# Kernel tuning notes

Hardware: AMD Instinct MI355X
Metric: run time of the kernel (lower is better)

## Reference

```python
"""Hybrid decoder layer (Hymba-style parallel head groups).

Per layer i (pre-RMSNorm everywhere, plain residual adds):
  h = h + 1/2 * SwiGLU_1(RMSNorm(h))                       macaron half-step FFN
  u = RMSNorm(h); z = u @ W_in (one combined projection, columns partitioned)
    mLSTM group : 4 heads, causal depthwise conv + SiLU on q/k, exponential input gate,
                  sigmoid forget gate, stabilised matrix memory in chunkwise-parallel form,
                  per-head RMSNorm, sigmoid output gate
    FoX group   : 8 heads, softmax attention with logit[t,s] += sum_{s<j<=t} log f_j,
                  swept in 128-query blocks over the causal key prefix, per-head RMSNorm
  h = h + concat(mLSTM heads, FoX heads) @ W_out
  h = h + 1/2 * SwiGLU_2(RMSNorm(h))                       macaron half-step FFN
  h = h + sigmoid(RMSNorm(h) @ W_g) * RMSNorm(p[i] @ W_p)  gated per-layer embedding
out = RMSNorm(h)

Inputs:  x (BATCH, SEQ, D_MODEL) f32, p (DEPTH, BATCH, SEQ, D_PLE) f32, per-layer weights
         stacked on a leading DEPTH axis.
Output:  (BATCH, SEQ, D_MODEL).
"""
import jax, jax.numpy as jnp
from jax import lax
import numpy as np

D_MODEL = 1024
BATCH = 8
SEQ = 4096
DEPTH = 1

D_PLE = 256
D_FF = 2816
NH_M = 4
DV_M = D_MODEL // 8
DK_M = DV_M // 2
CHUNK_M = 64
CONV_W = 4
NH_F = 8
DH_F = D_MODEL // 16
Q_BLOCK = 128
D_MIX = NH_M * DV_M + NH_F * DH_F
IN_SIZES = (2 * NH_M * DK_M, NH_M * DV_M, NH_M * DV_M, 2 * NH_M,
            NH_F * DH_F, NH_F * DH_F, NH_F * DH_F, NH_F)
N_IN = sum(IN_SIZES)
EPS = 1e-6
MLSTM_F_BIAS = 3.0
FOX_F_BIAS = 2.0


def rmsnorm(x, g):
    xf = x.astype(jnp.float32)
    y = xf * lax.rsqrt(jnp.mean(xf * xf, axis=-1, keepdims=True) + EPS)
    return (y * g.astype(jnp.float32)).astype(x.dtype)


def swiglu(x, w_gate, w_up, w_down):
    return (jax.nn.silu(x @ w_gate) * (x @ w_up)) @ w_down


def causal_depthwise_conv(x, w):
    return lax.conv_general_dilated(
        x, w[:, None, :].astype(x.dtype), window_strides=(1,),
        padding=[(w.shape[0] - 1, 0)], dimension_numbers=("NWC", "WIO", "NWC"),
        feature_group_count=x.shape[-1])


def head_rmsnorm(t, g):
    B, S, NH, DH = t.shape
    return rmsnorm(t, g.reshape(NH, DH)).reshape(B, S, NH * DH)


def mlstm_chunkwise(q, k, v, i_pre, f_pre):
    """Stabilised mLSTM, chunkwise-parallel. q,k (B,NH,S,DK), v (B,NH,S,DV), i_pre,f_pre (B,NH,S), f32.
    Recurrent meaning: C_t = f_t C_{t-1} + i_t k_t v_t^T, n_t = f_t n_{t-1} + i_t k_t,
    h_t = (q_t C_t) / max(|q_t . n_t|, 1), i_t = exp(i_pre), f_t = sigmoid(f_pre).
    """
    B, NH, S, DK = q.shape
    DV = v.shape[-1]
    L = CHUNK_M
    NC = S // L
    q = q.reshape(B, NH, NC, L, DK) * DK ** -0.5
    k = k.reshape(B, NH, NC, L, DK)
    v = v.reshape(B, NH, NC, L, DV)
    log_i = i_pre.reshape(B, NH, NC, L)
    log_f = jax.nn.log_sigmoid(f_pre).reshape(B, NH, NC, L)
    b = jnp.cumsum(log_f, axis=-1)
    g = b[..., -1]
    a = g[..., None] - b + log_i

    def step(carry, xs):
        C, n, m = carry
        k_c, v_c, a_c, g_c = xs
        m_new = jnp.maximum(g_c + m, jnp.max(a_c, axis=-1))
        decay = jnp.exp(g_c + m - m_new)
        w = jnp.exp(a_c - m_new[..., None])
        C_new = decay[..., None, None] * C + jnp.einsum("bhl,bhld,bhle->bhde", w, k_c, v_c)
        n_new = decay[..., None] * n + jnp.einsum("bhl,bhld->bhd", w, k_c)
        return (C_new, n_new, m_new), (C, n, m)

    init = (jnp.zeros((B, NH, DK, DV), jnp.float32), jnp.zeros((B, NH, DK), jnp.float32),
            jnp.zeros((B, NH), jnp.float32))
    xs = (jnp.moveaxis(k, 2, 0), jnp.moveaxis(v, 2, 0), jnp.moveaxis(a, 2, 0), jnp.moveaxis(g, 2, 0))
    _, (C_prev, n_prev, m_prev) = lax.scan(step, init, xs)
    C_prev = jnp.moveaxis(C_prev, 0, 2)
    n_prev = jnp.moveaxis(n_prev, 0, 2)
    m_prev = jnp.moveaxis(m_prev, 0, 2)

    inter = b + m_prev[..., None]
    causal = jnp.tril(jnp.ones((L, L), dtype=bool))
    D = jnp.where(causal, b[..., :, None] - b[..., None, :] + log_i[..., None, :], -jnp.inf)
    m_t = jnp.maximum(inter, jnp.max(D, axis=-1))
    w_inter = jnp.exp(inter - m_t)
    P = jnp.exp(D - m_t[..., None]) * jnp.einsum("bhcld,bhcsd->bhcls", q, k)
    num = (w_inter[..., None] * jnp.einsum("bhcld,bhcde->bhcle", q, C_prev)
           + jnp.einsum("bhcls,bhcse->bhcle", P, v))
    den = w_inter * jnp.einsum("bhcld,bhcd->bhcl", q, n_prev) + jnp.sum(P, axis=-1)
    h = num / jnp.maximum(jnp.abs(den), jnp.exp(-m_t))[..., None]
    return h.reshape(B, NH, S, DV)


def forgetting_attention(q, k, v, f_pre):
    """FoX: q,k,v (B,H,S,DH), f_pre (B,H,S). logit[t,s] = q_t.k_s/sqrt(d) + c_t - c_s, c = cumsum log f."""
    S = q.shape[2]
    scale = q.shape[-1] ** -0.5
    c = jnp.cumsum(jax.nn.log_sigmoid(f_pre.astype(jnp.float32)), axis=-1)
    outs = []
    for blk in range(S // Q_BLOCK):
        q0, q1 = blk * Q_BLOCK, (blk + 1) * Q_BLOCK
        logits = jnp.einsum("bhqd,bhkd->bhqk", q[:, :, q0:q1], k[:, :, :q1]).astype(jnp.float32) * scale
        logits = logits + c[:, :, q0:q1, None] - c[:, :, None, :q1]
        mask = (q0 + jnp.arange(Q_BLOCK))[:, None] >= jnp.arange(q1)[None, :]
        probs = jax.nn.softmax(jnp.where(mask, logits, -jnp.inf), axis=-1).astype(v.dtype)
        outs.append(jnp.einsum("bhqk,bhkd->bhqd", probs, v[:, :, :q1]))
    return jnp.concatenate(outs, axis=2)


def setup_inputs(seed: int = 0) -> dict:
    key = jax.random.key(seed)
    ks = jax.random.split(key, 24)
    f32 = jnp.float32

    def nrm(k, shape, fan_in):
        return jax.random.normal(k, shape, f32) * fan_in ** -0.5

    def gain(k, n):
        return 1.0 + 0.02 * jax.random.normal(k, (DEPTH, n), f32)

    b_gates = jnp.concatenate(
        [0.1 * jax.random.normal(ks[9], (DEPTH, NH_M), f32),
         MLSTM_F_BIAS + 0.1 * jax.random.normal(ks[10], (DEPTH, NH_M), f32)], axis=-1)
    return {
        "x": jax.random.normal(ks[0], (BATCH, SEQ, D_MODEL), f32),
        "p": jax.random.normal(ks[1], (DEPTH, BATCH, SEQ, D_PLE), f32),
        "ffn1_norm": gain(ks[2], D_MODEL),
        "ffn1_w_gate": nrm(ks[3], (DEPTH, D_MODEL, D_FF), D_MODEL),
        "ffn1_w_up": nrm(ks[4], (DEPTH, D_MODEL, D_FF), D_MODEL),
        "ffn1_w_down": nrm(ks[5], (DEPTH, D_FF, D_MODEL), D_FF),
        "mix_norm": gain(ks[6], D_MODEL),
        "w_in": nrm(ks[7], (DEPTH, D_MODEL, N_IN), D_MODEL),
        "conv_qk": nrm(ks[8], (DEPTH, CONV_W, 2 * NH_M * DK_M), CONV_W),
        "b_mlstm_gates": b_gates,
        "b_fox_f": FOX_F_BIAS + 0.1 * jax.random.normal(ks[11], (DEPTH, NH_F), f32),
        "mlstm_out_norm": gain(ks[12], NH_M * DV_M),
        "fox_out_norm": gain(ks[13], NH_F * DH_F),
        "w_out": nrm(ks[14], (DEPTH, D_MIX, D_MODEL), D_MIX),
        "ffn2_norm": gain(ks[15], D_MODEL),
        "ffn2_w_gate": nrm(ks[16], (DEPTH, D_MODEL, D_FF), D_MODEL),
        "ffn2_w_up": nrm(ks[17], (DEPTH, D_MODEL, D_FF), D_MODEL),
        "ffn2_w_down": nrm(ks[18], (DEPTH, D_FF, D_MODEL), D_FF),
        "ple_gate_norm": gain(ks[19], D_MODEL),
        "w_ple_gate": nrm(ks[20], (DEPTH, D_MODEL, D_MODEL), D_MODEL),
        "w_ple_proj": nrm(ks[21], (DEPTH, D_PLE, D_MODEL), D_PLE),
        "ple_proj_norm": gain(ks[22], D_MODEL),
        "final_norm": 1.0 + 0.02 * jax.random.normal(ks[23], (D_MODEL,), f32),
    }


def reference(x, p, ffn1_norm, ffn1_w_gate, ffn1_w_up, ffn1_w_down, mix_norm, w_in, conv_qk,
              b_mlstm_gates, b_fox_f, mlstm_out_norm, fox_out_norm, w_out, ffn2_norm,
              ffn2_w_gate, ffn2_w_up, ffn2_w_down, ple_gate_norm, w_ple_gate, w_ple_proj,
              ple_proj_norm, final_norm):
    B, S, _ = x.shape
    split_idx = [int(s) for s in np.cumsum(IN_SIZES)[:-1]]

    def heads(t, nh):
        return t.reshape(B, S, nh, -1).transpose(0, 2, 1, 3)

    h = x
    for i in range(DEPTH):
        h = h + 0.5 * swiglu(rmsnorm(h, ffn1_norm[i]), ffn1_w_gate[i], ffn1_w_up[i], ffn1_w_down[i])

        u = rmsnorm(h, mix_norm[i])
        z = u @ w_in[i]
        m_qk, m_v, m_o, m_if, f_q, f_k, f_v, f_f = jnp.split(z, split_idx, axis=-1)

        m_qk = jax.nn.silu(causal_depthwise_conv(m_qk, conv_qk[i]))
        m_q, m_k = jnp.split(m_qk, 2, axis=-1)
        gates = (m_if.astype(jnp.float32) + b_mlstm_gates[i].astype(jnp.float32)).transpose(0, 2, 1)
        h_m = mlstm_chunkwise(heads(m_q, NH_M).astype(jnp.float32), heads(m_k, NH_M).astype(jnp.float32),
                              heads(m_v, NH_M).astype(jnp.float32), gates[:, :NH_M], gates[:, NH_M:])
        h_m = h_m.astype(u.dtype).transpose(0, 2, 1, 3)
        y_m = head_rmsnorm(h_m, mlstm_out_norm[i]) * jax.nn.sigmoid(m_o)

        f_gate = (f_f + b_fox_f[i]).transpose(0, 2, 1)
        h_f = forgetting_attention(heads(f_q, NH_F), heads(f_k, NH_F), heads(f_v, NH_F), f_gate)
        y_f = head_rmsnorm(h_f.transpose(0, 2, 1, 3), fox_out_norm[i])

        h = h + jnp.concatenate([y_m, y_f], axis=-1) @ w_out[i]

        h = h + 0.5 * swiglu(rmsnorm(h, ffn2_norm[i]), ffn2_w_gate[i], ffn2_w_up[i], ffn2_w_down[i])

        gate = jax.nn.sigmoid(rmsnorm(h, ple_gate_norm[i]) @ w_ple_gate[i])
        h = h + gate * rmsnorm(p[i] @ w_ple_proj[i], ple_proj_norm[i])

    return rmsnorm(h, final_norm)
```

## Files before the change

### kernel.hip

```cpp
#include <hip/hip_runtime.h>
#include <hip/hip_cooperative_groups.h>
#include <hip/hip_bf16.h>
#include <cstdio>
#include <cstdint>
#include <cmath>
namespace cg = cooperative_groups;
namespace pg8 {
#define PG8_LAS __attribute__((address_space(3)))
typedef unsigned short bf16_t;
typedef short bf16x8 __attribute__((ext_vector_type(8)));
typedef float f32x4 __attribute__((ext_vector_type(4)));
typedef unsigned u32x4 __attribute__((ext_vector_type(4)));
constexpr int BM = 256, BK = 64, HALF = 128, HTB = HALF * BK * 2  , STAGE_BYTES = 8 * HTB, NXCD = 8, WGM = 8;

__host__ __device__ __forceinline__ int lds_byte(int r, int c) { const int st = (r >> 4) * 2 + (c >> 5), rr = r & 15, cc = c & 31, ob = rr * 64 + cc * 2; return st * 1024 + (ob ^ (((ob >> 9) & 1) << 5)); }
__host__ __device__ __forceinline__ void stage_rc(int b, int& R, int& C) { const int st = b / 1024, sb = b % 1024, swz = sb ^ (((sb >> 9) & 1) << 5); R = (st >> 1) * 16 + swz / 64; C = (st & 1) * 32 + (swz % 64) / 2; }
__host__ __device__ __forceinline__ int perm32(int rho) { const int n = rho >> 4, i = rho & 15; return 8 * (i >> 2) + 4 * n + (i & 3); }

struct Unit { int pm, pn; };
struct Gemm { const bf16_t* A; const bf16_t* Bt; int M, N, K; };

struct StaticOrder {
    int nM, nN, nwg, G, c;
    __host__ __device__ void init(int M, int N, int G_, int c_) { nM = M / BM; nN = N / BM; nwg = nM * nN; G = G_; c = c_; }
// ... 466 lines not shown
  #undef DMA_V
  #undef CMASK
  #undef START
  #undef CINIT
  #undef RESC
  #undef ROT
}
constexpr int ATTN_LDS_BYTES=LDS_BYTES;
#undef SBAR
#undef WAIT_BAR
}
#ifndef MK_MULTI
#define MK_MULTI 0
#endif
constexpr int NWAVES = 8, NTHR = 512;
constexpr int Mrows = 32768, DM_ = 1024, DFF = 2816, SEQL = 4096, DPLE = 256;
constexpr int NPH = 12;
constexpr size_t MiB = 1u << 20;
constexpr size_t WS_W1GU = 2 * MiB, WS_W1D = 14 * MiB, WS_WIN = 20 * MiB, WS_WOUT = 27 * MiB, WS_W2GU = 30 * MiB, WS_W2D = 42 * MiB, WS_WPG = 48 * MiB, WS_WPP = 50 * MiB;
constexpr size_t WS_GATES = 52 * MiB, WS_CL = 54 * MiB, WS_BARR = 55 * MiB, WS_RARR = 55 * MiB + 512 * 1024, WS_NLOC = 56 * MiB, WS_NPREV = 56 * MiB + 512 * 1024;
constexpr size_t WS_GARR = 57 * MiB, WS_MLOC = 57 * MiB + 65536, WS_MPREV = 57 * MiB + 131072;
constexpr size_t WS_SS0 = 58 * MiB, WS_SS1 = 60 * MiB, WS_SS2 = 62 * MiB, WS_SS3 = 64 * MiB, WS_SS4 = 66 * MiB, WS_SSP = 68 * MiB;
constexpr size_t WS_XN = 72 * MiB;
constexpr size_t WS_ACTZ = 136 * MiB;
constexpr size_t WS_YMIX = 328 * MiB;
constexpr size_t WS_UT = 392 * MiB;
constexpr size_t WS_CT = 456 * MiB;
constexpr size_t WS_PB = 488 * MiB;
constexpr size_t WS_END = 504 * MiB;
constexpr int LDS_BYTES = 147456;
constexpr int WIN_ROWS = 3328;

#define LAS __attribute__((address_space(3)))
typedef unsigned short bf16;
typedef unsigned v4u __attribute__((ext_vector_type(4)));
typedef float f32x4 __attribute__((ext_vector_type(4)));
typedef short bf16x8 __attribute__((ext_vector_type(8)));
#define LDS_WAIT() asm volatile("s_waitcnt lgkmcnt(0)" ::: "memory")
__device__ __forceinline__ unsigned f2bf(float f) { unsigned u = __builtin_bit_cast(unsigned, f); return (u + 0x7fffu + ((u >> 16) & 1u)) >> 16; }
__device__ __forceinline__ unsigned pk2(float lo, float hi) { return f2bf(lo) | (f2bf(hi) << 16); }
__device__ __forceinline__ float bf2f(unsigned h) { return __uint_as_float(h << 16); }
__device__ __forceinline__ float logsig_f(float x) { return fminf(x, 0.f) - log1pf(__expf(-fabsf(x))); }
__device__ __forceinline__ float sigm_f(float x) { return 1.0f / (1.0f + __expf(-x)); }

__device__ __forceinline__ int wmap(int map, int n) {
    if (map == 1) return ((n >> 7) << 8) + (n & 127);
    if (map == 2) return ((n >> 7) << 8) + 128 + (n & 127);
    if (map == 3) { if (n < 1536) return n; if (n < 1544) return 3072 + (n - 1536); if (n < 3080) return n - 8; return n; }
    return n;
}
__device__ __forceinline__ void p0_transpose_item(const float* __restrict__ W, int K, int N, bf16* WT, int map, const float* __restrict__ gain, LAS float* scr, int item, int lane) {
    const int nblk = (N + 31) / 32, kb = item / nblk, nb = item % nblk, k0 = 64 * kb, n0 = 32 * nb;
    const int nin = n0 + (lane & 31); const bool ok = nin < N;
#pragma unroll 8
    for (int i = 0; i < 32; ++i) { const int kk = 2 * i + (lane >> 5); float v = ok ? W[(size_t)(k0 + kk) * N + nin] : 0.f; if (gain) v *= gain[k0 + kk]; scr[kk * 33 + (lane & 31)] = v; }
    LDS_WAIT(); asm volatile("" ::: "memory");
    const int c = lane & 7;
#pragma unroll
    for (int j = 0; j < 4; ++j) { const int n = (lane >> 3) + 8 * j; const LAS float* s = scr + (8 * c) * 33 + n;
        v4u o; o.x = pk2(s[0 * 33], s[1 * 33]); o.y = pk2(s[2 * 33], s[3 * 33]); o.z = pk2(s[4 * 33], s[5 * 33]); o.w = pk2(s[6 * 33], s[7 * 33]);
        if (n0 + n < N) *(v4u*)(WT + (size_t)wmap(map, n0 + n) * K + k0 + 8 * c) = o; }
    LDS_WAIT(); asm volatile("" ::: "memory");
}

constexpr int LDS_LD = 72;
__device__ __forceinline__ bf16x8 frag(const LAS bf16* X, int r0, int k0, int lane) { return *(const LAS bf16x8*)(X + (r0 + (lane & 15)) * LDS_LD + k0 + 8 * (lane >> 4)); }
#define MMA16(a, b, c) __builtin_amdgcn_mfma_f32_16x16x32_bf16((a), (b), (c), 0, 0, 0)

struct Ptrs {
    const float* gates; float *barr, *rarr, *nloc, *nprev, *garr, *mloc, *mprev, *ut; bf16 *ct, *qkc, *z, *ymix; const float *conv, *gm;
};

struct LocRegs { v4u zq[2][4]; v4u vv[2]; float ip, fp; };
__device__ __forceinline__ void loc_load(LocRegs& R, int ci, const Ptrs& P) {
    const int tid = threadIdx.x, lane = tid & 63, wid = tid >> 6;
    const int bh = ci >> 6, c = ci & 63, b = bh >> 2, h = bh & 3;
    const size_t row0 = (size_t)b * SEQL + (size_t)c * 64;
    const int cg8 = tid & 15, tl = tid >> 4, isk = cg8 >> 3, zc = isk * 256 + h * 64 + (cg8 & 7) * 8;
#pragma unroll
    for (int p = 0; p < 2; ++p) { const int tpos = c * 64 + tl + 32 * p;
#pragma unroll
        for (int j = 0; j < 4; ++j) { int tp = tpos - 3 + j; tp = tp < 0 ? 0 : tp; R.zq[p][j] = *(const v4u*)(P.z + ((size_t)b * SEQL + tp) * 3072 + zc); }
        R.vv[p] = *(const v4u*)(P.z + (row0 + tl + 32 * p) * 3072 + 512 + h * 128 + cg8 * 8); }
    if (wid == 0) { R.ip = P.gates[(row0 + lane) * 16 + h]; R.fp = P.gates[(row0 + lane) * 16 + 4 + h]; } else { R.ip = 0.f; R.fp = 0.f; }
}
__device__ __forceinline__ void loc_compute(const LocRegs& R, int ci, LAS unsigned char* lds, const Ptrs& P) {
    const int tid = threadIdx.x, lane = tid & 63, wid = tid >> 6;
    const int bh = ci >> 6, c = ci & 63, b = bh >> 2, h = bh & 3;
    const size_t row0 = (size_t)b * SEQL + (size_t)c * 64;
    LAS bf16* KwT = (LAS bf16*)lds;
    LAS bf16* VT = (LAS bf16*)(lds + 9216);
    LAS float* wv = (LAS float*)(lds + 9216 + 18432);
    if (wid == 0) {
        float bc = logsig_f(R.fp);
#pragma unroll
        for (int o = 1; o < 64; o <<= 1) { const float t = __shfl_up(bc, o); if (lane >= o) bc += t; }
        const float g = __shfl(bc, 63);
        const float r = R.ip - bc; float rm = r;
#pragma unroll
        for (int o = 1; o < 64; o <<= 1) rm = fmaxf(rm, __shfl_xor(rm, o));
        wv[lane] = __expf(r - rm);
        P.barr[ci * 64 + lane] = bc; P.rarr[ci * 64 + lane] = r; if (lane == 0) { P.garr[ci] = g; P.mloc[ci] = g + rm; }
    }
    const int cg8 = tid & 15, tl = tid >> 4, isk = cg8 >> 3, zc = isk * 256 + h * 64 + (cg8 & 7) * 8;
    float kv[2][8];
    {
        float cw[4][8];
#pragma unroll
        for (int j = 0; j < 4; ++j) { const f32x4 a = *(const f32x4*)(P.conv + j * 512 + zc), d = *(const f32x4*)(P.conv + j * 512 + zc + 4);
#pragma unroll
            for (int i = 0; i < 4; ++i) { cw[j][i] = a[i]; cw[j][4 + i] = d[i]; } }
#pragma unroll
        for (int p = 0; p < 2; ++p) { const int t = tl + 32 * p, tpos = c * 64 + t; float a[8];
#pragma unroll
            for (int i = 0; i < 8; ++i) a[i] = 0.f;
#pragma unroll
            for (int j = 0; j < 4; ++j) { const float ok = (tpos - 3 + j) >= 0 ? 1.0f : 0.0f; const v4u zz = R.zq[p][j];
#pragma unroll
                for (int k = 0; k < 4; ++k) { a[2 * k] += (cw[j][2 * k] * ok) * bf2f(zz[k] & 0xffffu); a[2 * k + 1] += (cw[j][2 * k + 1] * ok) * __uint_as_float(zz[k] & 0xffff0000u); } }
            const float sc = isk ? 1.0f : 0.125f;
#pragma unroll
            for (int i = 0; i < 8; ++i) { a[i] = a[i] * sigm_f(a[i]) * sc; kv[p][i] = a[i]; }
            v4u o; o.x = pk2(a[0], a[1]); o.y = pk2(a[2], a[3]); o.z = pk2(a[4], a[5]); o.w = pk2(a[6], a[7]);
            *(v4u*)(P.qkc + (row0 + t) * 512 + zc) = o; }
    }
#pragma unroll
    for (int p = 0; p < 2; ++p) { const int s = tl + 32 * p; const v4u vv = R.vv[p];
#pragma unroll
        for (int k = 0; k < 4; ++k) { VT[(cg8 * 8 + 2 * k) * LDS_LD + s] = (bf16)(vv[k] & 0xffffu); VT[(cg8 * 8 + 2 * k + 1) * LDS_LD + s] = (bf16)(vv[k] >> 16); } }
    __syncthreads();
    if (isk) {
#pragma unroll
        for (int p = 0; p < 2; ++p) { const int t = tl + 32 * p; const float w = wv[t];
#pragma unroll
            for (int i = 0; i < 8; ++i) KwT[((cg8 & 7) * 8 + i) * LDS_LD + t] = (bf16)f2bf(kv[p][i] * w); }
    }
    __syncthreads();
    {
        f32x4 acc[4];
#pragma unroll
        for (int dj = 0; dj < 4; ++dj) acc[dj] = (f32x4){0.f, 0.f, 0.f, 0.f};
#pragma unroll
        for (int ks = 0; ks < 2; ++ks) { const bf16x8 a = frag(VT, 16 * wid, ks * 32, lane);
#pragma unroll
            for (int dj = 0; dj < 4; ++dj) acc[dj] = MMA16(a, frag(KwT, 16 * dj, ks * 32, lane), acc[dj]); }
        float* up = P.ut + (size_t)ci * 8192;
#pragma unroll
        for (int dj = 0; dj < 4; ++dj)
#pragma unroll
            for (int r = 0; r < 4; ++r) up[(16 * wid + 4 * (lane >> 4) + r) * 64 + 16 * dj + (lane & 15)] = acc[dj][r];
    }
    if (wid == 0) { float s = 0.f;
#pragma unroll 8
        for (int i = 0; i < 64; ++i) s += bf2f(KwT[lane * LDS_LD + i]);
        P.nloc[ci * 64 + lane] = s; }
    __syncthreads();
}
__device__ __forceinline__ void mlstm_local_phase(int first, int step, int n, LAS unsigned char* lds, const Ptrs& P) {
    LocRegs A, B; int it = first;
    if (it < n) loc_load(A, it, P);
    while (it < n) {
        const int n1 = it + step; if (n1 < n) loc_load(B, n1, P);
        loc_compute(A, it, lds, P);
        it = n1; if (it >= n) break;
        const int n2 = it + step; if (n2 < n) loc_load(A, n2, P);
        loc_compute(B, it, lds, P);
        it = n2;
    }
}

struct OutRegs { v4u q, k, ct[2], vv[2], mo[2]; float r, bt, mp, np; };
__device__ __forceinline__ void out_load(OutRegs& R, int ci, const Ptrs& P) {
    const int tid = threadIdx.x, lane = tid & 63, wid = tid >> 6;
    const int bh = ci >> 6, c = ci & 63, b = bh >> 2, h = bh & 3;
    const size_t row0 = (size_t)b * SEQL + (size_t)c * 64;
    const int t8 = tid >> 3, part = tid & 7, cg8 = tid & 15, tl = tid >> 4;
    R.q = *(const v4u*)(P.qkc + (row0 + t8) * 512 + h * 64 + part * 8);
    R.k = *(const v4u*)(P.qkc + (row0 + t8) * 512 + 256 + h * 64 + part * 8);
#pragma unroll
    for (int p = 0; p < 2; ++p) { const int idx = tid + 512 * p, e = idx >> 3, pp = idx & 7; R.ct[p] = *(const v4u*)(P.ct + (size_t)ci * 8192 + e * 64 + pp * 8);
        R.vv[p] = *(const v4u*)(P.z + (row0 + tl + 32 * p) * 3072 + 512 + h * 128 + cg8 * 8);
        R.mo[p] = *(const v4u*)(P.z + (row0 + t8) * 3072 + 1024 + h * 128 + part * 16 + 8 * p); }
    if (wid == 0) { R.r = P.rarr[ci * 64 + lane]; R.bt = P.barr[ci * 64 + lane]; R.mp = P.mprev[ci]; R.np = P.nprev[ci * 64 + lane]; } else { R.r = 0.f; R.bt = 0.f; R.mp = 0.f; R.np = 0.f; }
}
__device__ __forceinline__ void out_compute(const OutRegs& R, int ci, LAS unsigned char* lds, const Ptrs& P) {
    const int tid = threadIdx.x, lane = tid & 63, wid = tid >> 6;
    const int bh = ci >> 6, c = ci & 63, b = bh >> 2, h = bh & 3;
    const size_t row0 = (size_t)b * SEQL + (size_t)c * 64;
    LAS bf16* Qs = (LAS bf16*)lds; LAS bf16* Qw = (LAS bf16*)(lds + 9216); LAS bf16* Ks = (LAS bf16*)(lds + 18432); LAS bf16* Ps = (LAS bf16*)(lds + 27648);
    LAS bf16* VT = (LAS bf16*)(lds + 36864); LAS bf16* CTs = (LAS bf16*)(lds + 55296); LAS float* NUM = (LAS float*)(lds + 73728);
    LAS float* rvec = (LAS float*)(lds + 107520); LAS float* Mt = rvec + 64; LAS float* wint = rvec + 128; LAS float* emt = rvec + 192; LAS float* npv = rvec + 256; LAS float* denom = rvec + 320;
    if (wid == 0) {
        float cm = R.r;
#pragma unroll
        for (int o = 1; o < 64; o <<= 1) { const float t = __shfl_up(cm, o); if (lane >= o) cm = fmaxf(cm, t); }
        const float M = fmaxf(R.mp, cm);
        rvec[lane] = R.r; Mt[lane] = M; wint[lane] = __expf(R.mp - M); emt[lane] = __expf(-R.bt - M); npv[lane] = R.np;
    }
    const int t8 = tid >> 3, part = tid & 7;
    *(LAS v4u*)(Qs + t8 * LDS_LD + part * 8) = R.q; *(LAS v4u*)(Ks + t8 * LDS_LD + part * 8) = R.k;
#pragma unroll
    for (int p = 0; p < 2; ++p) { const int idx = tid + 512 * p, e = idx >> 3, pp = idx & 7; *(LAS v4u*)(CTs + e * LDS_LD + pp * 8) = R.ct[p]; }
    { const int cg8 = tid & 15, tl = tid >> 4;
#pragma unroll
      for (int p = 0; p < 2; ++p) { const int s = tl + 32 * p; const v4u vv = R.vv[p];
#pragma unroll
        for (int k = 0; k < 4; ++k) { VT[(cg8 * 8 + 2 * k) * LDS_LD + s] = (bf16)(vv[k] & 0xffffu); VT[(cg8 * 8 + 2 * k + 1) * LDS_LD + s] = (bf16)(vv[k] >> 16); } } }
    __syncthreads();
    { const float w = wint[t8]; const v4u q = R.q; v4u o;
#pragma unroll
      for (int k = 0; k < 4; ++k) o[k] = pk2(bf2f(q[k] & 0xffffu) * w, __uint_as_float(q[k] & 0xffff0000u) * w);
      *(LAS v4u*)(Qw + t8 * LDS_LD + part * 8) = o; }
    {
        const int ti = wid >> 1;
#pragma unroll
        for (int jj = 0; jj < 2; ++jj) { const int sj = 2 * (wid & 1) + jj; f32x4 acc = (f32x4){0.f, 0.f, 0.f, 0.f};
            if (sj <= ti) {
#pragma unroll
                for (int ks = 0; ks < 2; ++ks) acc = MMA16(frag(Qs, 16 * ti, ks * 32, lane), frag(Ks, 16 * sj, ks * 32, lane), acc);
            }
            const int s = 16 * sj + (lane & 15); const float rs = rvec[s];
#pragma unroll
            for (int r = 0; r < 4; ++r) { const int t = 16 * ti + 4 * (lane >> 4) + r; const float pv = (s <= t) ? __expf(rs - Mt[t]) * acc[r] : 0.f; Ps[t * LDS_LD + s] = (bf16)f2bf(pv); } }
    }
    __syncthreads();
    {
        const v4u q = R.q, pp = *(const LAS v4u*)(Ps + t8 * LDS_LD + part * 8); float dot = 0.f, ps = 0.f;
#pragma unroll
        for (int k = 0; k < 4; ++k) { dot += bf2f(q[k] & 0xffffu) * npv[part * 8 + 2 * k] + __uint_as_float(q[k] & 0xffff0000u) * npv[part * 8 + 2 * k + 1]; ps += bf2f(pp[k] & 0xffffu) + __uint_as_float(pp[k] & 0xffff0000u); }
        float v = wint[t8] * dot + ps; v += __shfl_xor(v, 1); v += __shfl_xor(v, 2); v += __shfl_xor(v, 4);
        if (part == 0) denom[t8] = fmaxf(fabsf(v), emt[t8]);
    }
    {
        const int ti = wid >> 1, eh = wid & 1; f32x4 acc[4];
#pragma unroll
        for (int ej = 0; ej < 4; ++ej) acc[ej] = (f32x4){0.f, 0.f, 0.f, 0.f};
#pragma unroll
        for (int ks = 0; ks < 2; ++ks) { const bf16x8 a = frag(Qw, 16 * ti, ks * 32, lane);
#pragma unroll
            for (int ej = 0; ej < 4; ++ej) acc[ej] = MMA16(a, frag(CTs, 64 * eh + 16 * ej, ks * 32, lane), acc[ej]); }
#pragma unroll
        for (int ks = 0; ks < 2; ++ks) { const bf16x8 a = frag(Ps, 16 * ti, ks * 32, lane);
#pragma unroll
            for (int ej = 0; ej < 4; ++ej) acc[ej] = MMA16(a, frag(VT, 64 * eh + 16 * ej, ks * 32, lane), acc[ej]); }
#pragma unroll
        for (int ej = 0; ej < 4; ++ej)
#pragma unroll
            for (int r = 0; r < 4; ++r) NUM[(16 * ti + 4 * (lane >> 4) + r) * 132 + 64 * eh + 16 * ej + (lane & 15)] = acc[ej][r];
    }
    __syncthreads();
    {
        const float rd = 1.0f / denom[t8]; float hv[16]; float ss = 0.f;
#pragma unroll
        for (int i = 0; i < 4; ++i) { const f32x4 x = *(const LAS f32x4*)(NUM + t8 * 132 + part * 16 + 4 * i);
#pragma unroll
            for (int k = 0; k < 4; ++k) { hv[4 * i + k] = x[k] * rd; ss += hv[4 * i + k] * hv[4 * i + k]; } }
        ss += __shfl_xor(ss, 1); ss += __shfl_xor(ss, 2); ss += __shfl_xor(ss, 4);
        const float rs = 1.0f / sqrtf(ss * (1.0f / 128.0f) + 1e-6f);
        const float* gmp = P.gm + h * 128 + part * 16; bf16* yo = P.ymix + (row0 + t8) * 1024 + h * 128 + part * 16;
#pragma unroll
// ... 57 lines not shown
        __builtin_amdgcn_s_sleep(1);
        if ((++sp & 255u) == 0u) { if (xb_ld(&bar[XB_TMO])) break; if (sp > XB_SPIN_CAP) { atomicAdd(&bar[XB_TMO], 1u); break; } }
    }
    nloc = mine > 0u ? mine : 1u; nx = cnt > 0u ? cnt : 1u;
}

__device__ __forceinline__ void xcd_barrier(const XcdBarrier& b) {
    asm volatile("s_waitcnt vmcnt(0)" ::: "memory");
    __syncthreads();
    if (threadIdx.x == 0) {
        unsigned* bar = b.bar;
        __builtin_amdgcn_s_waitcnt(0);
        unsigned nloc = b.st[0], nx = b.st[1];
        if (nloc == 0u) { xcd_barrier_complete(bar, b.x, nloc, nx); b.st[0] = nloc; b.st[1] = nx; }
        const unsigned old = xb_add(&bar[XB_XSUB(b.x)], 1u);
        const unsigned gen = old / nloc;
        if (old + 1u == (gen + 1u) * nloc) {
            __builtin_amdgcn_fence(__ATOMIC_RELEASE, "agent");
            asm volatile("s_waitcnt vmcnt(0)" ::: "memory");
            const unsigned og = xb_add(&bar[XB_TOP], 1u);
            const unsigned tg = og / nx;
            if (og + 1u == (tg + 1u) * nx) xb_add(&bar[XB_TOPGEN], 1u);
            else XB_SPIN(xb_ld(&bar[XB_TOPGEN]) == tg, bar);
            __builtin_amdgcn_fence(__ATOMIC_ACQUIRE, "agent");
            xb_add(&bar[XB_XGEN(b.x)], 1u);
            asm volatile("s_waitcnt vmcnt(0)" ::: "memory");
        } else {
            XB_SPIN(xb_ld(&bar[XB_XGEN(b.x)]) == gen, bar);
            __builtin_amdgcn_fence(__ATOMIC_ACQUIRE, "agent");
            asm volatile("s_waitcnt vmcnt(0)" ::: "memory");
        }
    }
    __syncthreads();
}

struct Args { const float* in[23]; float* out; unsigned char* ws; int ph_lo, ph_hi; };
__global__ void __launch_bounds__(NTHR, 2) hymba_fwd(Args args) {
    extern __shared__ __attribute__((aligned(16))) unsigned char lds_raw[];
    LAS unsigned char* lds = (LAS unsigned char*)lds_raw;
    cg::grid_group grid = cg::this_grid();
    const int tid = threadIdx.x, lane = tid & 63, wave = __builtin_amdgcn_readfirstlane(tid >> 6);
    const int G = gridDim.x; const int bx = blockIdx.x; const int vcu = (G % 8 == 0) ? (bx % 8) * (G / 8) + bx / 8 : bx;
#define H (args.out)
#define W1GU ((bf16*)(args.ws + WS_W1GU))
#define W1D ((bf16*)(args.ws + WS_W1D))
#define WIN ((bf16*)(args.ws + WS_WIN))
#define WOUT ((bf16*)(args.ws + WS_WOUT))
#define W2GU ((bf16*)(args.ws + WS_W2GU))
#define W2D ((bf16*)(args.ws + WS_W2D))
#define WPG ((bf16*)(args.ws + WS_WPG))
#define WPP ((bf16*)(args.ws + WS_WPP))
#define GATES ((float*)(args.ws + WS_GATES))
#define CLG ((float*)(args.ws + WS_CL))
#define SS0 ((float*)(args.ws + WS_SS0))
#define SS1 ((float*)(args.ws + WS_SS1))
#define SS2 ((float*)(args.ws + WS_SS2))
#define SS3 ((float*)(args.ws + WS_SS3))
#define SS4 ((float*)(args.ws + WS_SS4))
#define SSP ((float*)(args.ws + WS_SSP))
#define XN ((bf16*)(args.ws + WS_XN))
#define ACT ((bf16*)(args.ws + WS_ACTZ))
#define Z ((bf16*)(args.ws + WS_ACTZ))
#define YMIX ((bf16*)(args.ws + WS_YMIX))
#define PROJ ((bf16*)(args.ws + WS_YMIX))
#define PB ((bf16*)(args.ws + WS_PB))
#define MKPTRS() Ptrs P; { unsigned char* ws_ = args.ws; P.gates = (const float*)(ws_ + WS_GATES); P.barr = (float*)(ws_ + WS_BARR); P.rarr = (float*)(ws_ + WS_RARR); P.nloc = (float*)(ws_ + WS_NLOC); P.nprev = (float*)(ws_ + WS_NPREV); \
    P.garr = (float*)(ws_ + WS_GARR); P.mloc = (float*)(ws_ + WS_MLOC); P.mprev = (float*)(ws_ + WS_MPREV); P.ut = (float*)(ws_ + WS_UT); P.ct = (bf16*)(ws_ + WS_CT); \
    P.qkc = (bf16*)(ws_ + WS_XN); P.z = (bf16*)(ws_ + WS_ACTZ); P.ymix = (bf16*)(ws_ + WS_YMIX); P.conv = args.in[8]; P.gm = args.in[11]; }
    const int lo = args.ph_lo, hi = args.ph_hi;
#ifndef PH_MASK
#define PH_MASK 0xFFF
#endif
#ifndef PROBE_REP
#define PROBE_REP 0
#endif
#define IN(k) (((PH_MASK >> (k)) & 1) && lo <= (k) && (k) < hi)
#define REPS(k) _Pragma("unroll") for (int rep_ = 0; rep_ < 1 + ((PROBE_REP >> (k)) & 1); ++rep_)
#define SEAM(k) do { if (IN(k) && IN((k) + 1)) { if ((k) == 0) grid.sync(); else xcd_barrier(bar); } } while (0)
    const int gw = vcu * NWAVES + wave, NGW = G * NWAVES;
    if (tid < 8) ((LAS unsigned*)(lds + 131072))[tid] = 0u;
    __syncthreads();
    XcdBarrier bar; bar.bar = (unsigned*)args.ws; bar.x = 0; bar.st = nullptr;
    if (hi - lo > 1) bar = xcd_barrier_post((unsigned*)args.ws, (volatile LAS unsigned*)(lds + 131072));

    if (IN(0)) REPS(0) { if (rep_) xcd_barrier(bar);
        LAS float* scr = (LAS float*)(lds + wave * 16384);
        constexpr int I_GU = 16 * 88, I_D = 44 * 32, I_IN = 16 * 97, I_O = 16 * 32, I_PP = 4 * 32;
        constexpr int NITEMS = 4 * I_GU + 2 * I_D + I_IN + 2 * I_O + I_PP;
        for (int it = gw; it < NITEMS; it += NGW) {
            int r = it, wi, gi = -1, K = DM_, N = DFF, map = 0; size_t wso;
            if (r < I_GU) { wi = 3; gi = 2; wso = WS_W1GU; map = 1; }
            else if ((r -= I_GU) < I_GU) { wi = 4; gi = 2; wso = WS_W1GU; map = 2; }
            else if ((r -= I_GU) < I_D) { wi = 5; wso = WS_W1D; K = DFF; N = DM_; }
            else if ((r -= I_D) < I_IN) { wi = 7; gi = 6; wso = WS_WIN; N = 3088; map = 3; }
            else if ((r -= I_IN) < I_O) { wi = 13; wso = WS_WOUT; N = DM_; }
            else if ((r -= I_O) < I_GU) { wi = 15; gi = 14; wso = WS_W2GU; map = 1; }
            else if ((r -= I_GU) < I_GU) { wi = 16; gi = 14; wso = WS_W2GU; map = 2; }
            else if ((r -= I_GU) < I_D) { wi = 17; wso = WS_W2D; K = DFF; N = DM_; }
            else if ((r -= I_D) < I_O) { wi = 19; gi = 18; wso = WS_WPG; N = DM_; }
            else { r -= I_O; wi = 20; wso = WS_WPP; K = DPLE; N = DM_; }
            p0_transpose_item(args.in[wi], K, N, (bf16*)(args.ws + wso), map, gi >= 0 ? args.in[gi] : nullptr, scr, r, lane);
        }
        { v4u* zp = (v4u*)(WIN + (size_t)3088 * 1024); const int nz = (WIN_ROWS - 3088) * 1024 * 2 / 16;
          for (int i = bx * NTHR + tid; i < nz; i += G * NTHR) zp[i] = (v4u){0u, 0u, 0u, 0u}; }
        for (int m = gw; m < Mrows; m += NGW) {
            const f32x4* xr = (const f32x4*)(args.in[0] + (size_t)m * 1024) + lane; f32x4 v[4]; float s = 0.f;
#pragma unroll
            for (int j = 0; j < 4; ++j) { v[j] = xr[64 * j]; s += (v[j][0] * v[j][0] + v[j][1] * v[j][1]) + (v[j][2] * v[j][2] + v[j][3] * v[j][3]); }
#pragma unroll
            for (int o = 1; o < 64; o <<= 1) s += __shfl_xor(s, o);
            unsigned long long* o8 = (unsigned long long*)(XN + (size_t)m * 1024) + lane;
#pragma unroll
            for (int j = 0; j < 4; ++j) o8[64 * j] = (unsigned long long)pk2(v[j][0], v[j][1]) | ((unsigned long long)pk2(v[j][2], v[j][3]) << 32);
            if (lane < 16) SS0[(size_t)m * 16 + lane] = lane == 0 ? s : 0.f;
        }
        { const f32x4* pp = (const f32x4*)args.in[1]; unsigned long long* po = (unsigned long long*)PB; const int n4 = Mrows * DPLE / 4;
          for (int i = bx * NTHR + tid; i < n4; i += G * NTHR) { const f32x4 v = pp[i]; po[i] = (unsigned long long)pk2(v[0], v[1]) | ((unsigned long long)pk2(v[2], v[3]) << 32); } }
    }
    SEAM(0);
    if (IN(1)) REPS(1) { if (rep_) xcd_barrier(bar); pg8::Gemm g{XN, W1GU, Mrows, 2 * DFF, DM_}; pg8::StaticOrder S; S.init(Mrows, 2 * DFF, G, bx);
        pg8::EpiSwiGLU E{ACT, SS0, DFF}; pg8::gemm_phase<pg8::EpiSwiGLU, pg8::StaticOrder, true, true>(lds, g, S, E); }
    SEAM(1);
    if (IN(2)) REPS(2) { if (rep_) xcd_barrier(bar); pg8::Gemm g{ACT, W1D, Mrows, DM_, DFF}; pg8::StaticOrder S; S.init(Mrows, DM_, G, bx);
        pg8::EpiResid E{args.in[0], H, XN, SS1, 0.5f}; pg8::gemm_phase<pg8::EpiResid, pg8::StaticOrder, true, true>(lds, g, S, E); }
    SEAM(2);
    if (IN(3)) REPS(3) { if (rep_) xcd_barrier(bar); pg8::Gemm g{XN, WIN, Mrows, WIN_ROWS, DM_}; pg8::StaticOrder S; S.init(Mrows, WIN_ROWS, G, bx);
        pg8::EpiZ E{Z, GATES, SS1, args.in[9], args.in[10], 0.125f * 1.4426950408889634f}; pg8::gemm_phase<pg8::EpiZ, pg8::StaticOrder, true, true>(lds, g, S, E); }
    SEAM(3);
    if (IN(4)) REPS(4) { if (rep_) xcd_barrier(bar);
        if (wave == 7 && vcu < 64) {
            const int b = vcu >> 3, h = vcu & 7; const float* gp = GATES + ((size_t)b * SEQL + lane * 64) * 16 + 8 + h; float s = 0.f;
#pragma unroll 8
            for (int j = 0; j < 64; ++j) s += logsig_f(gp[j * 16]);
            float inc = s;
#pragma unroll
            for (int o = 1; o < 64; o <<= 1) { const float t = __shfl_up(inc, o); if (lane >= o) inc += t; }
            float run = inc - s; float* co = CLG + (size_t)vcu * SEQL + lane * 64;
#pragma unroll 8
            for (int j = 0; j < 64; ++j) { run += logsig_f(gp[j * 16]); co[j] = run * 1.4426950408889634f; }
        }
        MKPTRS();
        mlstm_local_phase(vcu, G, 2048, lds, P);
    }
    SEAM(4);
    if (IN(5)) REPS(5) { if (rep_) xcd_barrier(bar);
        MKPTRS();
        const float* __restrict__ ut = P.ut; bf16* __restrict__ ct = P.ct;
        for (int eid = bx * NTHR + tid; eid < 32 * 8192; eid += G * NTHR) {
            const int bh = eid >> 13, idx = eid & 8191; float C = 0.f, m = 0.f;
            for (int c0 = 0; c0 < 64; c0 += 8) { float u[8];
#pragma unroll
                for (int j = 0; j < 8; ++j) u[j] = ut[((size_t)(bh * 64 + c0 + j) << 13) + idx];
#pragma unroll
                for (int j = 0; j < 8; ++j) { const int ci = bh * 64 + c0 + j; const float g = P.garr[ci], ml = P.mloc[ci]; const float mn = fmaxf(g + m, ml);
                    ct[((size_t)ci << 13) + idx] = (bf16)f2bf(C); if (idx == 0) P.mprev[ci] = m;
                    C = __expf(g + m - mn) * C + __expf(ml - mn) * u[j]; m = mn; } }
        }
        for (int eid = bx * NTHR + tid; eid < 32 * 64; eid += G * NTHR) {
            const int bh = eid >> 6, d = eid & 63; float n = 0.f, m = 0.f;
            for (int c = 0; c < 64; ++c) { const int ci = bh * 64 + c; const float g = P.garr[ci], ml = P.mloc[ci]; const float mn = fmaxf(g + m, ml);
                P.nprev[ci * 64 + d] = n; n = __expf(g + m - mn) * n + __expf(ml - mn) * P.nloc[ci * 64 + d]; m = mn; }
        }
    }
    SEAM(5);
    if (IN(6)) { constexpr int R6 = 1 + ((PROBE_REP >> 6) & 1), R6A = 1 + ((PROBE_REP >> 7) & 1);
        { MKPTRS();
        mlstm_out_phase(vcu, G, 2048 * R6, lds, P); }
        __syncthreads();
        LAS float* cl = (LAS float*)(lds + 86016); int cur_bh = -1;
        const int nu = (1024 + G - 1) / G;
        for (int i2 = 0; i2 < nu * R6A; ++i2) { const int i = i2 % nu;
            int bh, qb;
            if (G == 256) { const int s = vcu & 3; bh = vcu >> 2; qb = (i == 0) ? s : (i == 1) ? 7 - s : (i == 2) ? 8 + s : 15 - s; }
            else { const int idx = i * G + vcu; if (idx >= 1024) break; bh = idx >> 4; qb = idx & 15; }
            if (bh != cur_bh) { __syncthreads();
                for (int k = tid; k < SEQL / 4; k += NTHR) *(LAS f32x4*)(cl + 4 * k) = *(const f32x4*)(CLG + (size_t)bh * SEQL + 4 * k);
                cur_bh = bh; __syncthreads(); }
            attn_body::attn_unit<8>(bh >> 3, bh & 7, qb, (const attn_body::bf16*)(Z + 1536), (const attn_body::bf16*)(Z + 2048), (const attn_body::bf16*)(Z + 2560), (attn_body::bf16*)(YMIX + 512), (char*)lds_raw, (attn_body::lds_fptr)cl, args.in[12]);
        }
    }
    SEAM(6);
    if (IN(7)) { pg8::Gemm g{YMIX, WOUT, Mrows, DM_, DM_}; pg8::StaticOrder S; S.init(Mrows, DM_, G, bx);
        pg8::EpiResid E{H, H, XN, SS2, 1.0f}; pg8::gemm_phase<pg8::EpiResid, pg8::StaticOrder, true, true>(lds, g, S, E); }
    SEAM(7);
    if (IN(8)) REPS(8) { if (rep_) xcd_barrier(bar); pg8::Gemm g{XN, W2GU, Mrows, 2 * DFF, DM_}; pg8::StaticOrder S; S.init(Mrows, 2 * DFF, G, bx);
        pg8::EpiSwiGLU E{ACT, SS2, DFF}; pg8::gemm_phase<pg8::EpiSwiGLU, pg8::StaticOrder, true, true>(lds, g, S, E); }
    SEAM(8);
    if (IN(9)) {
        { pg8::Gemm g{ACT, W2D, Mrows, DM_, DFF}; pg8::StaticOrder S; S.init(Mrows, DM_, G, bx);
          pg8::EpiResid E{H, H, XN, SS3, 0.5f}; pg8::gemm_phase<pg8::EpiResid, pg8::StaticOrder, true, true>(lds, g, S, E); }
        { pg8::Gemm g{PB, WPP, Mrows, DM_, DPLE}; pg8::StaticOrder S; S.init(Mrows, DM_, G, bx);
          pg8::EpiProj E{PROJ, SSP}; pg8::gemm_phase<pg8::EpiProj, pg8::StaticOrder, true, true>(lds, g, S, E); }
    }
    SEAM(9);
    if (IN(10)) { pg8::Gemm g{XN, WPG, Mrows, DM_, DM_}; pg8::StaticOrder S; S.init(Mrows, DM_, G, bx);
        pg8::EpiPle E{H, PROJ, SS3, SSP, args.in[21], SS4}; pg8::gemm_phase<pg8::EpiPle, pg8::StaticOrder, true, true>(lds, g, S, E); }
    SEAM(10);
    if (IN(11)) {
        const f32x4* gf = (const f32x4*)args.in[22];
        for (int m = gw; m < Mrows; m += NGW) { const float rs = pg8::row_rstd(SS4, m); f32x4* hp = (f32x4*)(H + (size_t)m * 1024) + lane;
#pragma unroll
            for (int j = 0; j < 4; ++j) { const f32x4 v = hp[64 * j]; hp[64 * j] = v * rs * gf[64 * j + lane]; } }
    }
#undef IN
#undef SEAM
}

extern "C" void kernel_launch(void* const* d_in, const int* in_sizes, int n_in, void* d_out, int out_size, void* d_ws, size_t ws_size, hipStream_t stream) {
    static int grid = 0;
    if (grid == 0) {
        if (n_in != 23 || out_size != Mrows * DM_ || ws_size < WS_END) { fprintf(stderr, "kernel_launch: unexpected shapes (n_in %d out %d ws %zu)\n", n_in, out_size, ws_size); grid = -1; return; }
        int dev = 0, cus = 0, per_cu = 0;
        hipGetDevice(&dev); hipDeviceGetAttribute(&cus, hipDeviceAttributeMultiprocessorCount, dev);
        if (hipFuncSetAttribute((const void*)hymba_fwd, hipFuncAttributeMaxDynamicSharedMemorySize, LDS_BYTES) != hipSuccess) { fprintf(stderr, "kernel_launch: hipFuncSetAttribute failed\n"); grid = -1; return; }
        if (hipOccupancyMaxActiveBlocksPerMultiprocessor(&per_cu, (const void*)hymba_fwd, NTHR, LDS_BYTES) != hipSuccess || per_cu < 1) { fprintf(stderr, "kernel_launch: occupancy query says %d\n", per_cu); per_cu = 1; }
        (void)hipGetLastError();
        grid = cus * (per_cu > 1 ? 1 : per_cu);
    }
    if (grid < 0) return;
    if (hipMemsetAsync(d_ws, 0, 65536, stream) != hipSuccess) { fprintf(stderr, "kernel_launch: memset failed\n"); return; }
    Args a{};
    for (int i = 0; i < 23; ++i) a.in[i] = (const float*)d_in[i];
    a.out = (float*)d_out; a.ws = (unsigned char*)d_ws;
#if MK_MULTI
    for (int ph = 0; ph < NPH; ++ph) { a.ph_lo = ph; a.ph_hi = ph + 1; hipLaunchKernelGGL(hymba_fwd, dim3(grid), dim3(NTHR), LDS_BYTES, stream, a); }
#else
    a.ph_lo = 0; a.ph_hi = NPH; void* kargs[] = {&a};
    hipError_t e = hipLaunchCooperativeKernel((void*)hymba_fwd, dim3(grid), dim3(NTHR), kargs, LDS_BYTES, stream);
    if (e != hipSuccess) fprintf(stderr, "cooperative launch failed: %s (grid %d)\n", hipGetErrorString(e), grid);
#endif
}
```

Before: 2.208 ms.

## Parallelize FoX log-forget cumsum, vectorize carry scan, batch loads in row passes

Replaces the single-wave-per-head serial cumulative log-forget scan with 1024 segment tasks spread over all waves, storing segment totals that are added when the cumulative array is loaded into LDS for attention. The mLSTM inter-chunk state scan now handles two elements per thread with vector loads and deeper unroll. The V-tile loads are remapped so each lane reads a contiguous slice and writes its own LDS column. The input-normalisation and final-norm passes and the weight transpose are restructured to issue all global loads before use, for more memory-level parallelism. Costs are extra prefix-offset work per attention head load and more register pressure.

```diff
diff --git a/kernel.hip b/kernel.hip
--- a/kernel.hip
+++ b/kernel.hip
@@ -542,8 +542,11 @@
 __device__ __forceinline__ void p0_transpose_item(const float* __restrict__ W, int K, int N, bf16* WT, int map, const float* __restrict__ gain, LAS float* scr, int item, int lane) {
     const int nblk = (N + 31) / 32, kb = item / nblk, nb = item % nblk, k0 = 64 * kb, n0 = 32 * nb;
     const int nin = n0 + (lane & 31); const bool ok = nin < N;
-#pragma unroll 8
-    for (int i = 0; i < 32; ++i) { const int kk = 2 * i + (lane >> 5); float v = ok ? W[(size_t)(k0 + kk) * N + nin] : 0.f; if (gain) v *= gain[k0 + kk]; scr[kk * 33 + (lane & 31)] = v; }
+    float wv_[32];
+#pragma unroll
+    for (int i = 0; i < 32; ++i) { const int kk = 2 * i + (lane >> 5); wv_[i] = ok ? W[(size_t)(k0 + kk) * N + nin] : 0.f; }
+#pragma unroll
+    for (int i = 0; i < 32; ++i) { const int kk = 2 * i + (lane >> 5); float v = wv_[i]; if (gain) v *= gain[k0 + kk]; scr[kk * 33 + (lane & 31)] = v; }
     LDS_WAIT(); asm volatile("" ::: "memory");
     const int c = lane & 7;
 #pragma unroll
@@ -571,7 +574,7 @@
     for (int p = 0; p < 2; ++p) { const int tpos = c * 64 + tl + 32 * p;
 #pragma unroll
         for (int j = 0; j < 4; ++j) { int tp = tpos - 3 + j; tp = tp < 0 ? 0 : tp; R.zq[p][j] = *(const v4u*)(P.z + ((size_t)b * SEQL + tp) * 3072 + zc); }
-        R.vv[p] = *(const v4u*)(P.z + (row0 + tl + 32 * p) * 3072 + 512 + h * 128 + cg8 * 8); }
+        R.vv[p] = *(const v4u*)(P.z + (row0 + lane) * 3072 + 512 + h * 128 + wid * 16 + 8 * p); }
     if (wid == 0) { R.ip = P.gates[(row0 + lane) * 16 + h]; R.fp = P.gates[(row0 + lane) * 16 + 4 + h]; } else { R.ip = 0.f; R.fp = 0.f; }
 }
 __device__ __forceinline__ void loc_compute(const LocRegs& R, int ci, LAS unsigned char* lds, const Ptrs& P) {
@@ -615,9 +618,9 @@
             *(v4u*)(P.qkc + (row0 + t) * 512 + zc) = o; }
     }
 #pragma unroll
-    for (int p = 0; p < 2; ++p) { const int s = tl + 32 * p; const v4u vv = R.vv[p];
-#pragma unroll
-        for (int k = 0; k < 4; ++k) { VT[(cg8 * 8 + 2 * k) * LDS_LD + s] = (bf16)(vv[k] & 0xffffu); VT[(cg8 * 8 + 2 * k + 1) * LDS_LD + s] = (bf16)(vv[k] >> 16); } }
+    for (int p = 0; p < 2; ++p) { const v4u vv = R.vv[p];
+#pragma unroll
+        for (int k = 0; k < 4; ++k) { VT[(wid * 16 + 8 * p + 2 * k) * LDS_LD + lane] = (bf16)(vv[k] & 0xffffu); VT[(wid * 16 + 8 * p + 2 * k + 1) * LDS_LD + lane] = (bf16)(vv[k] >> 16); } }
     __syncthreads();
     if (isk) {
 #pragma unroll
@@ -669,7 +672,7 @@
     R.k = *(const v4u*)(P.qkc + (row0 + t8) * 512 + 256 + h * 64 + part * 8);
 #pragma unroll
     for (int p = 0; p < 2; ++p) { const int idx = tid + 512 * p, e = idx >> 3, pp = idx & 7; R.ct[p] = *(const v4u*)(P.ct + (size_t)ci * 8192 + e * 64 + pp * 8);
-        R.vv[p] = *(const v4u*)(P.z + (row0 + tl + 32 * p) * 3072 + 512 + h * 128 + cg8 * 8);
+        R.vv[p] = *(const v4u*)(P.z + (row0 + lane) * 3072 + 512 + h * 128 + wid * 16 + 8 * p);
         R.mo[p] = *(const v4u*)(P.z + (row0 + t8) * 3072 + 1024 + h * 128 + part * 16 + 8 * p); }
     if (wid == 0) { R.r = P.rarr[ci * 64 + lane]; R.bt = P.barr[ci * 64 + lane]; R.mp = P.mprev[ci]; R.np = P.nprev[ci * 64 + lane]; } else { R.r = 0.f; R.bt = 0.f; R.mp = 0.f; R.np = 0.f; }
 }
@@ -691,11 +694,11 @@
     *(LAS v4u*)(Qs + t8 * LDS_LD + part * 8) = R.q; *(LAS v4u*)(Ks + t8 * LDS_LD + part * 8) = R.k;
 #pragma unroll
     for (int p = 0; p < 2; ++p) { const int idx = tid + 512 * p, e = idx >> 3, pp = idx & 7; *(LAS v4u*)(CTs + e * LDS_LD + pp * 8) = R.ct[p]; }
-    { const int cg8 = tid & 15, tl = tid >> 4;
-#pragma unroll
-      for (int p = 0; p < 2; ++p) { const int s = tl + 32 * p; const v4u vv = R.vv[p];
-#pragma unroll
-        for (int k = 0; k < 4; ++k) { VT[(cg8 * 8 + 2 * k) * LDS_LD + s] = (bf16)(vv[k] & 0xffffu); VT[(cg8 * 8 + 2 * k + 1) * LDS_LD + s] = (bf16)(vv[k] >> 16); } } }
+    {
+#pragma unroll
+      for (int p = 0; p < 2; ++p) { const v4u vv = R.vv[p];
+#pragma unroll
+        for (int k = 0; k < 4; ++k) { VT[(wid * 16 + 8 * p + 2 * k) * LDS_LD + lane] = (bf16)(vv[k] & 0xffffu); VT[(wid * 16 + 8 * p + 2 * k + 1) * LDS_LD + lane] = (bf16)(vv[k] >> 16); } } }
     __syncthreads();
     { const float w = wint[t8]; const v4u q = R.q; v4u o;
 #pragma unroll
@@ -859,6 +862,7 @@
 #define WPP ((bf16*)(args.ws + WS_WPP))
 #define GATES ((float*)(args.ws + WS_GATES))
 #define CLG ((float*)(args.ws + WS_CL))
+#define SEGT ((float*)(args.ws + WS_MPREV + 65536))
 #define SS0 ((float*)(args.ws + WS_SS0))
 #define SS1 ((float*)(args.ws + WS_SS1))
 #define SS2 ((float*)(args.ws + WS_SS2))
@@ -910,16 +914,24 @@
         }
         { v4u* zp = (v4u*)(WIN + (size_t)3088 * 1024); const int nz = (WIN_ROWS - 3088) * 1024 * 2 / 16;
           for (int i = bx * NTHR + tid; i < nz; i += G * NTHR) zp[i] = (v4u){0u, 0u, 0u, 0u}; }
-        for (int m = gw; m < Mrows; m += NGW) {
-            const f32x4* xr = (const f32x4*)(args.in[0] + (size_t)m * 1024) + lane; f32x4 v[4]; float s = 0.f;
-#pragma unroll
-            for (int j = 0; j < 4; ++j) { v[j] = xr[64 * j]; s += (v[j][0] * v[j][0] + v[j][1] * v[j][1]) + (v[j][2] * v[j][2] + v[j][3] * v[j][3]); }
-#pragma unroll
-            for (int o = 1; o < 64; o <<= 1) s += __shfl_xor(s, o);
-            unsigned long long* o8 = (unsigned long long*)(XN + (size_t)m * 1024) + lane;
-#pragma unroll
-            for (int j = 0; j < 4; ++j) o8[64 * j] = (unsigned long long)pk2(v[j][0], v[j][1]) | ((unsigned long long)pk2(v[j][2], v[j][3]) << 32);
-            if (lane < 16) SS0[(size_t)m * 16 + lane] = lane == 0 ? s : 0.f;
+        for (int m0 = 2 * gw; m0 < Mrows; m0 += 2 * NGW) {
+            f32x4 v[2][4]; float sq[2];
+#pragma unroll
+            for (int rr = 0; rr < 2; ++rr) { const f32x4* xr = (const f32x4*)(args.in[0] + (size_t)(m0 + rr) * 1024) + lane;
+#pragma unroll
+                for (int j = 0; j < 4; ++j) v[rr][j] = xr[64 * j]; }
+#pragma unroll
+            for (int rr = 0; rr < 2; ++rr) { float s = 0.f;
+#pragma unroll
+                for (int j = 0; j < 4; ++j) s += (v[rr][j][0] * v[rr][j][0] + v[rr][j][1] * v[rr][j][1]) + (v[rr][j][2] * v[rr][j][2] + v[rr][j][3] * v[rr][j][3]);
+#pragma unroll
+                for (int o = 1; o < 64; o <<= 1) s += __shfl_xor(s, o);
+                sq[rr] = s; }
+#pragma unroll
+            for (int rr = 0; rr < 2; ++rr) { unsigned long long* o8 = (unsigned long long*)(XN + (size_t)(m0 + rr) * 1024) + lane;
+#pragma unroll
+                for (int j = 0; j < 4; ++j) o8[64 * j] = (unsigned long long)pk2(v[rr][j][0], v[rr][j][1]) | ((unsigned long long)pk2(v[rr][j][2], v[rr][j][3]) << 32);
+                if (lane < 16) SS0[(size_t)(m0 + rr) * 16 + lane] = lane == 0 ? sq[rr] : 0.f; }
         }
         { const f32x4* pp = (const f32x4*)args.in[1]; unsigned long long* po = (unsigned long long*)PB; const int n4 = Mrows * DPLE / 4;
           for (int i = bx * NTHR + tid; i < n4; i += G * NTHR) { const f32x4 v = pp[i]; po[i] = (unsigned long long)pk2(v[0], v[1]) | ((unsigned long long)pk2(v[2], v[3]) << 32); } }
@@ -935,16 +947,16 @@
         pg8::EpiZ E{Z, GATES, SS1, args.in[9], args.in[10], 0.125f * 1.4426950408889634f}; pg8::gemm_phase<pg8::EpiZ, pg8::StaticOrder, true, true>(lds, g, S, E); }
     SEAM(3);
     if (IN(4)) REPS(4) { if (rep_) xcd_barrier(bar);
-        if (wave == 7 && vcu < 64) {
-            const int b = vcu >> 3, h = vcu & 7; const float* gp = GATES + ((size_t)b * SEQL + lane * 64) * 16 + 8 + h; float s = 0.f;
-#pragma unroll 8
-            for (int j = 0; j < 64; ++j) s += logsig_f(gp[j * 16]);
-            float inc = s;
+        for (int task = wave * G + vcu; task < 1024; task += NGW) {
+            const int bhf = task >> 4, seg = task & 15, b = bhf >> 3, h = bhf & 7; const int t0 = seg * 256 + 4 * lane;
+            const float* gp = GATES + ((size_t)b * SEQL + t0) * 16 + 8 + h;
+            const float v0 = logsig_f(gp[0]), v1 = v0 + logsig_f(gp[16]), v2 = v1 + logsig_f(gp[32]), v3 = v2 + logsig_f(gp[48]);
+            float inc = v3;
 #pragma unroll
             for (int o = 1; o < 64; o <<= 1) { const float t = __shfl_up(inc, o); if (lane >= o) inc += t; }
-            float run = inc - s; float* co = CLG + (size_t)vcu * SEQL + lane * 64;
-#pragma unroll 8
-            for (int j = 0; j < 64; ++j) { run += logsig_f(gp[j * 16]); co[j] = run * 1.4426950408889634f; }
+            const float ex = inc - v3;
+            *(f32x4*)(CLG + (size_t)bhf * SEQL + t0) = (f32x4){ex + v0, ex + v1, ex + v2, ex + v3};
+            if (lane == 63) SEGT[task] = inc;
         }
         MKPTRS();
         mlstm_local_phase(vcu, G, 2048, lds, P);
@@ -953,15 +965,15 @@
     if (IN(5)) REPS(5) { if (rep_) xcd_barrier(bar);
         MKPTRS();
         const float* __restrict__ ut = P.ut; bf16* __restrict__ ct = P.ct;
-        for (int eid = bx * NTHR + tid; eid < 32 * 8192; eid += G * NTHR) {
-            const int bh = eid >> 13, idx = eid & 8191; float C = 0.f, m = 0.f;
-            for (int c0 = 0; c0 < 64; c0 += 8) { float u[8];
-#pragma unroll
-                for (int j = 0; j < 8; ++j) u[j] = ut[((size_t)(bh * 64 + c0 + j) << 13) + idx];
-#pragma unroll
-                for (int j = 0; j < 8; ++j) { const int ci = bh * 64 + c0 + j; const float g = P.garr[ci], ml = P.mloc[ci]; const float mn = fmaxf(g + m, ml);
-                    ct[((size_t)ci << 13) + idx] = (bf16)f2bf(C); if (idx == 0) P.mprev[ci] = m;
-                    C = __expf(g + m - mn) * C + __expf(ml - mn) * u[j]; m = mn; } }
+        for (int e2 = bx * NTHR + tid; e2 < 32 * 4096; e2 += G * NTHR) {
+            const int bh = e2 >> 12, idx = (e2 & 4095) * 2; float C0 = 0.f, C1 = 0.f, m = 0.f;
+            for (int c0 = 0; c0 < 64; c0 += 16) { pg8::f32x2 u[16];
+#pragma unroll
+                for (int j = 0; j < 16; ++j) u[j] = *(const pg8::f32x2*)(ut + ((size_t)(bh * 64 + c0 + j) << 13) + idx);
+#pragma unroll
+                for (int j = 0; j < 16; ++j) { const int ci = bh * 64 + c0 + j; const float g = P.garr[ci], ml = P.mloc[ci]; const float mn = fmaxf(g + m, ml);
+                    *(unsigned*)(ct + ((size_t)ci << 13) + idx) = pk2(C0, C1); if (idx == 0) P.mprev[ci] = m;
+                    const float dec = __expf(g + m - mn), wu = __expf(ml - mn); C0 = dec * C0 + wu * u[j].x; C1 = dec * C1 + wu * u[j].y; m = mn; } }
         }
         for (int eid = bx * NTHR + tid; eid < 32 * 64; eid += G * NTHR) {
             const int bh = eid >> 6, d = eid & 63; float n = 0.f, m = 0.f;
@@ -981,7 +993,10 @@
             if (G == 256) { const int s = vcu & 3; bh = vcu >> 2; qb = (i == 0) ? s : (i == 1) ? 7 - s : (i == 2) ? 8 + s : 15 - s; }
             else { const int idx = i * G + vcu; if (idx >= 1024) break; bh = idx >> 4; qb = idx & 15; }
             if (bh != cur_bh) { __syncthreads();
-                for (int k = tid; k < SEQL / 4; k += NTHR) *(LAS f32x4*)(cl + 4 * k) = *(const f32x4*)(CLG + (size_t)bh * SEQL + 4 * k);
+                for (int k = tid; k < SEQL / 4; k += NTHR) { const int sg = k >> 6; float off = 0.f;
+#pragma unroll
+                    for (int q = 0; q < 15; ++q) { const float sv = SEGT[bh * 16 + q]; off += q < sg ? sv : 0.f; }
+                    const f32x4 v = *(const f32x4*)(CLG + (size_t)bh * SEQL + 4 * k); *(LAS f32x4*)(cl + 4 * k) = (v + off) * 1.4426950408889634f; }
                 cur_bh = bh; __syncthreads(); }
             attn_body::attn_unit<8>(bh >> 3, bh & 7, qb, (const attn_body::bf16*)(Z + 1536), (const attn_body::bf16*)(Z + 2048), (const attn_body::bf16*)(Z + 2560), (attn_body::bf16*)(YMIX + 512), (char*)lds_raw, (attn_body::lds_fptr)cl, args.in[12]);
         }
@@ -1005,9 +1020,15 @@
     SEAM(10);
     if (IN(11)) {
         const f32x4* gf = (const f32x4*)args.in[22];
-        for (int m = gw; m < Mrows; m += NGW) { const float rs = pg8::row_rstd(SS4, m); f32x4* hp = (f32x4*)(H + (size_t)m * 1024) + lane;
-#pragma unroll
-            for (int j = 0; j < 4; ++j) { const f32x4 v = hp[64 * j]; hp[64 * j] = v * rs * gf[64 * j + lane]; } }
+        for (int m0 = 2 * gw; m0 < Mrows; m0 += 2 * NGW) { f32x4 v[2][4]; float rs[2];
+#pragma unroll
+            for (int rr = 0; rr < 2; ++rr) { rs[rr] = pg8::row_rstd(SS4, m0 + rr); const f32x4* hp = (const f32x4*)(H + (size_t)(m0 + rr) * 1024) + lane;
+#pragma unroll
+                for (int j = 0; j < 4; ++j) v[rr][j] = hp[64 * j]; }
+#pragma unroll
+            for (int rr = 0; rr < 2; ++rr) { f32x4* hp = (f32x4*)(H + (size_t)(m0 + rr) * 1024) + lane;
+#pragma unroll
+                for (int j = 0; j < 4; ++j) hp[64 * j] = v[rr][j] * rs[rr] * gf[64 * j + lane]; } }
     }
 #undef IN
 #undef SEAM
```

After: 2.090 ms. 1.06x faster.
